# Optimization experiments

Hardware: AMD Instinct MI355X
Metric: run time of the kernel (lower is better)

Reference implementation:

```python
import jax
import jax.numpy as jnp
from jax import lax
import numpy as np

D_MODEL = 1024
BATCH = 32
SEQ = 256
DEPTH = 2
DEC_BATCH = 2
DEC_SEQ = 2048
PAST_LEN = 512

GRID_W = 64
N_BRANCH = 4
BRANCH_W = 256
MLA_HEADS = 4
MLA_Q_LORA = 256
MLA_KV_LORA = 128
MLA_NOPE = 64
MLA_ROPE = 32
MLA_V = 64
MLA_SCALE = (MLA_NOPE + MLA_ROPE) ** -0.5
FNET_GROUPS = 4
FNET_CH = BRANCH_W // FNET_GROUPS
GLA_HEADS = 4
GLA_DK = 32
GLA_DV = 64
GLA_GATE_RANK = 16
GLA_TAU = 16.0
GLA_CHUNK = 64
SWA_HEADS = 4
SWA_KV_HEADS = 2
SWA_GROUP = SWA_HEADS // SWA_KV_HEADS
SWA_HEAD_DIM = 64
SWA_WINDOW = 128
SWA_SCALE = SWA_HEAD_DIM ** -0.5
ATTN_BLOCK = 128
PEER_HEADS = 8
PEER_N_KEYS = 128
PEER_N_EXPERTS = PEER_N_KEYS * PEER_N_KEYS
PEER_KEY_DIM = 256
PEER_HALF = PEER_KEY_DIM // 2
PEER_TOPK = 16
PEER_TOKEN_BLOCK = 128

ROPE_THETA = 10000.0
NORM_EPS = 1e-6
DEEPNORM_ALPHA = (2.0 * DEPTH) ** 0.25
DEEPNORM_BETA = (8.0 * DEPTH) ** -0.25

IN_SPLITS = (
    ('mla_q', MLA_Q_LORA),
    ('mla_kv', MLA_KV_LORA + MLA_ROPE),
    ('fnet', BRANCH_W),
    ('gla_q', GLA_HEADS * GLA_DK),
    ('gla_k', GLA_HEADS * GLA_DK),
    ('gla_v', GLA_HEADS * GLA_DV),
    ('gla_g', BRANCH_W),
    ('gla_af', GLA_GATE_RANK),
    ('gla_ab', GLA_GATE_RANK),
    ('swa_q', SWA_HEADS * SWA_HEAD_DIM),
    ('swa_k', SWA_KV_HEADS * SWA_HEAD_DIM),
    ('swa_v', SWA_KV_HEADS * SWA_HEAD_DIM),
    ('gates', N_BRANCH * D_MODEL),
)
IN_NAMES = tuple(n for n, _ in IN_SPLITS)
IN_OFFSETS = tuple(int(o) for o in np.cumsum([w for _, w in IN_SPLITS])[:-1])
IN_WIDTH = int(sum(w for _, w in IN_SPLITS))


def layer_norm(x, g=None, b=None):
    xf = x.astype(jnp.float32)
    mu = jnp.mean(xf, -1, keepdims=True)
    var = jnp.mean(jnp.square(xf - mu), -1, keepdims=True)
    y = (xf - mu) * lax.rsqrt(var + NORM_EPS)
    if g is not None:
        y = y * g.astype(jnp.float32) + b.astype(jnp.float32)
    return y.astype(x.dtype)


def rms_norm(x, g):
    xf = x.astype(jnp.float32)
    y = xf * lax.rsqrt(jnp.mean(xf * xf, -1, keepdims=True) + NORM_EPS) * g.astype(jnp.float32)
    return y.astype(x.dtype)


def axial_rope(x):
    n = x.shape[-2]
    half = x.shape[-1] // 2
    t = jnp.arange(n)
    rows = (t // GRID_W).astype(jnp.float32)
    cols = (t % GRID_W).astype(jnp.float32)
    freqs = ROPE_THETA ** (-jnp.arange(0, half, 2, dtype=jnp.float32) / half)

    def rot(xa, pos):
        ang = pos[:, None] * freqs[None, :]
        cos, sin = jnp.cos(ang), jnp.sin(ang)
        x1, x2 = xa[..., :half // 2], xa[..., half // 2:]
        return jnp.concatenate([x1 * cos - x2 * sin, x2 * cos + x1 * sin], -1)

    xf = x.astype(jnp.float32)
    return jnp.concatenate([rot(xf[..., :half], rows), rot(xf[..., half:], cols)], -1).astype(x.dtype)


def softmax_with_sink(s, sink):
    if sink is None:
        return jax.nn.softmax(s, -1)
    s_all = jnp.concatenate([s, jnp.broadcast_to(sink, s[..., :1].shape)], -1)
    return jax.nn.softmax(s_all, -1)[..., :-1]


def dense_attention(q, k, v, scale, sink=None):
    b, hk, g, sq, dk = q.shape
    nb = sq // ATTN_BLOCK
    qb = jnp.moveaxis(q.reshape(b, hk, g, nb, ATTN_BLOCK, dk), 3, 0)
    sink_b = None if sink is None else sink.astype(jnp.float32)[None, :, :, None, None]

    def one_block(qi):
        s = jnp.einsum('bhgqd,bhkd->bhgqk', qi, k, preferred_element_type=jnp.float32) * scale
        p = softmax_with_sink(s, sink_b)
        return jnp.einsum('bhgqk,bhkd->bhgqd', p.astype(v.dtype), v)

    o = lax.map(one_block, qb)
    return jnp.moveaxis(o, 0, 3).reshape(b, hk, g, sq, v.shape[-1])


def windowed_attention(q, k, v, k_ctx, v_ctx, sink):
    b, hk, g, s, dh = q.shape
    blk = SWA_WINDOW
    nb = s // blk
    qb = q.reshape(b, hk, g, nb, blk, dh)

    def band(x):
        xp = jnp.pad(x, ((0, 0), (0, 0), (blk, blk), (0, 0))).reshape(b, hk, nb + 2, blk, x.shape[-1])
        return jnp.concatenate([xp[:, :, :-2], xp[:, :, 1:-1], xp[:, :, 2:]], axis=3)

    kb, vb = band(k), band(v)
    qpos = jnp.arange(nb)[:, None] * blk + jnp.arange(blk)[None, :]
    kpos = (jnp.arange(nb)[:, None] - 1) * blk + jnp.arange(3 * blk)[None, :]
    rel = kpos[:, None, :] - qpos[:, :, None]
    valid = (jnp.abs(rel) <= SWA_WINDOW) & (kpos[:, None, :] >= 0) & (kpos[:, None, :] < s)
    s_band = jnp.einsum('bhgnqd,bhnkd->bhgnqk', qb, kb, preferred_element_type=jnp.float32) * SWA_SCALE
    s_band = jnp.where(valid, s_band, -jnp.inf)
    s_ctx = jnp.einsum('bhgnqd,bhld->bhgnql', qb, k_ctx, preferred_element_type=jnp.float32) * SWA_SCALE
    p = softmax_with_sink(jnp.concatenate([s_band, s_ctx], -1),
                          sink.astype(jnp.float32)[None, :, :, None, None, None])
    p_band, p_ctx = p[..., :3 * blk], p[..., 3 * blk:]
    o = (jnp.einsum('bhgnqk,bhnkd->bhgnqd', p_band.astype(v.dtype), vb)
         + jnp.einsum('bhgnql,bhld->bhgnqd', p_ctx.astype(v.dtype), v_ctx))
    return o.reshape(b, hk, g, s, dh)


def gla_scan(q, k, v, log_a, s0):
    b, s, h, dk = q.shape
    dv = v.shape[-1]
    n = s // GLA_CHUNK
    f32 = jnp.float32
    qc, kc, vc, ac = [t.astype(f32).reshape(b, n, GLA_CHUNK, h, t.shape[-1]) for t in (q, k, v, log_a)]
    cum = jnp.cumsum(ac, axis=2)
    causal = jnp.tril(jnp.ones((GLA_CHUNK, GLA_CHUNK), dtype=bool))
    decay = jnp.exp(jnp.minimum(cum[:, :, :, None] - cum[:, :, None, :], 0.0))
    att = jnp.sum(qc[:, :, :, None] * kc[:, :, None, :] * decay, -1)
    att = jnp.where(causal[:, :, None], att, 0.0)
    o_intra = jnp.einsum('bntsh,bnshv->bnthv', att, vc)
    last = cum[:, :, -1:]
    u = jnp.einsum('bnshk,bnshv->bnhkv', kc * jnp.exp(last - cum), vc)
    g = jnp.exp(last[:, :, 0])

    def step(state, xs):
        g_n, u_n = xs
        return g_n[..., None] * state + u_n, state

    s_final, s_in = lax.scan(step, s0.astype(f32), (jnp.moveaxis(g, 1, 0), jnp.moveaxis(u, 1, 0)))
    s_in = jnp.moveaxis(s_in, 0, 1)
    o_inter = jnp.einsum('bnthk,bnhkv->bnthv', qc * jnp.exp(cum), s_in)
    return (o_intra + o_inter).reshape(b, s, h, dv).astype(v.dtype), s_final.astype(v.dtype)


def gla_bidirectional(parts, lp, s0_fwd, s0_bwd):
    b, s, _ = parts['gla_q'].shape
    q = parts['gla_q'].reshape(b, s, GLA_HEADS, GLA_DK) * (GLA_DK ** -0.5)
    k = parts['gla_k'].reshape(b, s, GLA_HEADS, GLA_DK)
    v = parts['gla_v'].reshape(b, s, GLA_HEADS, GLA_DV)

    def log_decay(a_low, w2, b2):
        z = (a_low @ w2 + b2).astype(jnp.float32)
        return (jax.nn.log_sigmoid(z) / GLA_TAU).reshape(b, s, GLA_HEADS, GLA_DK)

    la_f = log_decay(parts['gla_af'], lp['w_gla_a_fwd'], lp['b_gla_a_fwd'])
    la_b = log_decay(parts['gla_ab'], lp['w_gla_a_bwd'], lp['b_gla_a_bwd'])
    o_f, s_f = gla_scan(q, k, v, la_f, s0_fwd)
    flip = lambda t: jnp.flip(t, axis=1)
    o_b, s_b = gla_scan(flip(q), flip(k), flip(v), flip(la_b), s0_bwd)
    o = rms_norm(o_f + flip(o_b), lp['gla_norm']).reshape(b, s, BRANCH_W)
    return o * jax.nn.silu(parts['gla_g']), s_f, s_b


def fourier_mix(f):
    b, s, _ = f.shape
    fg = f.astype(jnp.float32).reshape(b, s, FNET_GROUPS, FNET_CH)
    return jnp.fft.fft2(fg, axes=(1, 3), norm='ortho').real.reshape(b, s, BRANCH_W).astype(f.dtype)


def mla_project(parts, lp, positional):
    b, s, _ = parts['mla_q'].shape
    q = (rms_norm(parts['mla_q'], lp['mla_q_norm']) @ lp['w_uq'])
    q = q.reshape(b, s, MLA_HEADS, MLA_NOPE + MLA_ROPE).transpose(0, 2, 1, 3)
    q_nope, q_rope = q[..., :MLA_NOPE], q[..., MLA_NOPE:]
    ckv = rms_norm(parts['mla_kv'][..., :MLA_KV_LORA], lp['mla_kv_norm'])
    k_rope = parts['mla_kv'][..., MLA_KV_LORA:]
    if positional:
        q_rope = axial_rope(q_rope)
        k_rope = axial_rope(k_rope)
    return jnp.concatenate([q_nope, q_rope], -1), ckv, k_rope


def mla_expand(ckv, k_rope, w_ukv):
    b, s, _ = ckv.shape
    kv = (ckv @ w_ukv).reshape(b, s, MLA_HEADS, MLA_NOPE + MLA_V).transpose(0, 2, 1, 3)
    k_nope, v = kv[..., :MLA_NOPE], kv[..., MLA_NOPE:]
    k = jnp.concatenate([k_nope, jnp.broadcast_to(k_rope[:, None], (b, MLA_HEADS, s, MLA_ROPE))], -1)
    return k, v


def mla_attend(q, k, v):
    o = dense_attention(q[:, :, None], k, v, MLA_SCALE)[:, :, 0]
    b, h, s, dv = o.shape
    return o.transpose(0, 2, 1, 3).reshape(b, s, h * dv)


def swa_project(parts, positional):
    b, s, _ = parts['swa_q'].shape
    q = parts['swa_q'].reshape(b, s, SWA_KV_HEADS, SWA_GROUP, SWA_HEAD_DIM).transpose(0, 2, 3, 1, 4)
    k = parts['swa_k'].reshape(b, s, SWA_KV_HEADS, SWA_HEAD_DIM).transpose(0, 2, 1, 3)
    v = parts['swa_v'].reshape(b, s, SWA_KV_HEADS, SWA_HEAD_DIM).transpose(0, 2, 1, 3)
    if positional:
        q = axial_rope(q)
        k = axial_rope(k)
    return q, k, v


def swa_merge_heads(o):
    b, hk, g, s, dh = o.shape
    return o.transpose(0, 3, 1, 2, 4).reshape(b, s, hk * g * dh)


def merge_branches(branches, gates, lp):
    b, s = branches.shape[:2]
    proj = jnp.einsum('bsnc,ncd->bsnd', branches, lp['w_branch'])
    g = jax.nn.sigmoid(gates.reshape(b, s, N_BRANCH, D_MODEL))
    return jnp.sum(g * proj, axis=2) @ lp['w_out']


def context_mixer(u, lp):
# ... rest of the reference not shown
```

## Files before the change

### kernel.hip

```cpp
#include <hip/hip_runtime.h>
#include <hip/hip_cooperative_groups.h>
#include <cstdio>
#include <cstdint>
namespace cg = cooperative_groups;

#ifndef MULTI
#define MULTI 0
#endif

typedef unsigned short bf16_t;
using bf16x8 = __attribute__((ext_vector_type(8))) short;
using f32x4 = __attribute__((ext_vector_type(4))) float;
using u32x4 = __attribute__((ext_vector_type(4))) unsigned int;

#define T_ALL 12288
#define T_CTX 8192
#define NEG_INF (-__builtin_inff())

__device__ __forceinline__ int tidx() {
  int t = threadIdx.x;
  asm volatile("" : "+v"(t));
  return t;
}
__device__ __forceinline__ bf16_t f2bf(float f) {
// ... 50 lines not shown
constexpr size_t OFF_Cch = OFF_keysbf + (((2ull * 16 * 128 * 128 * 2) + 255ull) & ~255ull);
constexpr size_t OFF_A256 = OFF_Cch + (((128ull * 64 * 2) + 255ull) & ~255ull);
constexpr size_t OFF_A2048 = OFF_A256 + (((256ull * 512 * 2) + 255ull) & ~255ull);
constexpr size_t OFF_mada = OFF_A2048 + (((2048ull * 4096 * 2) + 255ull) & ~255ull);
constexpr size_t OFF_xbuf = OFF_mada + (((2ull * 3 * 6144 * 4) + 255ull) & ~255ull);
constexpr size_t OFF_u = OFF_xbuf + 256ull;
constexpr size_t OFF_hbuf = OFF_u + (((12288ull * 1024 * 2) + 255ull) & ~255ull);
constexpr size_t OFF_gates = OFF_hbuf + (((12288ull * 1984 * 4) + 255ull) & ~255ull);
constexpr size_t OFF_qn = OFF_gates + (((12288ull * 4096 * 2) + 255ull) & ~255ull);
constexpr size_t OFF_ckv_all = OFF_qn + (((12288ull * 256 * 2) + 255ull) & ~255ull);
constexpr size_t OFF_Qa = OFF_ckv_all + (((13312ull * 128 * 2) + 255ull) & ~255ull);
constexpr size_t OFF_Ka_ctx = OFF_Qa + (((12288ull * 384 * 2) + 255ull) & ~255ull);
constexpr size_t OFF_Ka_lat = OFF_Ka_ctx + (((32ull * 4 * 256 * 96 * 2) + 255ull) & ~255ull);
constexpr size_t OFF_Va_ctx = OFF_Ka_lat + (((2ull * 4 * 2560 * 96 * 2) + 255ull) & ~255ull);
constexpr size_t OFF_Va_lat = OFF_Va_ctx + (((32ull * 4 * 256 * 64 * 2) + 255ull) & ~255ull);
constexpr size_t OFF_Qd = OFF_Va_lat + (((2ull * 4 * 2560 * 64 * 2) + 255ull) & ~255ull);
constexpr size_t OFF_Kd_ctx = OFF_Qd + (((12288ull * 256 * 2) + 255ull) & ~255ull);
constexpr size_t OFF_Kd_lat = OFF_Kd_ctx + (((32ull * 2 * 256 * 64 * 2) + 255ull) & ~255ull);
constexpr size_t OFF_Vd_ctx = OFF_Kd_lat + (((2ull * 2 * 2560 * 64 * 2) + 255ull) & ~255ull);
constexpr size_t OFF_Vd_lat = OFF_Vd_ctx + (((32ull * 2 * 256 * 64 * 2) + 255ull) & ~255ull);
constexpr size_t OFF_fnet = OFF_Vd_lat + (((2ull * 2 * 2560 * 64 * 2) + 255ull) & ~255ull);
constexpr size_t OFF_Yt_ctx = OFF_fnet + (((12288ull * 256 * 2) + 255ull) & ~255ull);
constexpr size_t OFF_Yt_lat = OFF_Yt_ctx + (((32ull * 256 * 512 * 2) + 255ull) & ~255ull);
constexpr size_t OFF_br = OFF_Yt_lat + (((2ull * 256 * 4096 * 2) + 255ull) & ~255ull);
constexpr size_t OFF_un = OFF_br + (((12288ull * 1024 * 2) + 255ull) & ~255ull);
constexpr size_t OFF_sin_ = OFF_un + (((1536ull * 2048 * 4) + 255ull) & ~255ull);
constexpr size_t OFF_gn = OFF_sin_ + (((1536ull * 2048 * 4) + 255ull) & ~255ull);
constexpr size_t OFF_pidx = OFF_gn + (((1536ull * 32 * 4) + 255ull) & ~255ull);
constexpr size_t OFF_pw = OFF_pidx + (((12288ull * 128 * 4) + 255ull) & ~255ull);
constexpr size_t OFF_bar = OFF_pw + (((12288ull * 128 * 4) + 255ull) & ~255ull);
constexpr size_t WS_TOTAL_OLD = OFF_pw + (((12288ull * 128 * 4) + 255ull) & ~255ull);
constexpr size_t OFF_tabU = OFF_bar + 16384ull;
constexpr size_t OFF_tabV = OFF_tabU + 2ull * 16384 * 1024;
constexpr size_t WS_TOTAL = OFF_tabV + 2ull * 16384 * 1024;
#define W_tabU ((unsigned char*)(p.ws + OFF_tabU))
#define W_tabV ((unsigned char*)(p.ws + OFF_tabV))
#define W_Wt_in ((bf16_t*)(p.ws + OFF_Wt_in))
#define W_Wt_uq ((bf16_t*)(p.ws + OFF_Wt_uq))
#define W_Wt_ukv ((bf16_t*)(p.ws + OFF_Wt_ukv))
#define W_Wt_br ((bf16_t*)(p.ws + OFF_Wt_br))
#define W_Wt_out ((bf16_t*)(p.ws + OFF_Wt_out))
#define W_Wt_pq ((bf16_t*)(p.ws + OFF_Wt_pq))
#define W_keysbf ((bf16_t*)(p.ws + OFF_keysbf))
#define W_Cch ((bf16_t*)(p.ws + OFF_Cch))
#define W_A256 ((bf16_t*)(p.ws + OFF_A256))
#define W_A2048 ((bf16_t*)(p.ws + OFF_A2048))
#define W_mada ((float*)(p.ws + OFF_mada))
#define W_xbuf ((float*)(p.ws + OFF_xbuf))
#define W_u ((bf16_t*)(p.ws + OFF_u))
#define W_hbuf ((float*)(p.ws + OFF_hbuf))
#define W_gates ((bf16_t*)(p.ws + OFF_gates))
#define W_qn ((bf16_t*)(p.ws + OFF_qn))
#define W_ckv_all ((bf16_t*)(p.ws + OFF_ckv_all))
#define W_Qa ((bf16_t*)(p.ws + OFF_Qa))
#define W_Ka_ctx ((bf16_t*)(p.ws + OFF_Ka_ctx))
#define W_Ka_lat ((bf16_t*)(p.ws + OFF_Ka_lat))
#define W_Va_ctx ((bf16_t*)(p.ws + OFF_Va_ctx))
#define W_Va_lat ((bf16_t*)(p.ws + OFF_Va_lat))
#define W_Qd ((bf16_t*)(p.ws + OFF_Qd))
#define W_Kd_ctx ((bf16_t*)(p.ws + OFF_Kd_ctx))
#define W_Kd_lat ((bf16_t*)(p.ws + OFF_Kd_lat))
#define W_Vd_ctx ((bf16_t*)(p.ws + OFF_Vd_ctx))
#define W_Vd_lat ((bf16_t*)(p.ws + OFF_Vd_lat))
#define W_fnet ((bf16_t*)(p.ws + OFF_fnet))
#define W_Yt_ctx ((bf16_t*)(p.ws + OFF_Yt_ctx))
#define W_Yt_lat ((bf16_t*)(p.ws + OFF_Yt_lat))
#define W_br ((bf16_t*)(p.ws + OFF_br))
#define W_un ((float*)(p.ws + OFF_un))
#define W_sin_ ((float*)(p.ws + OFF_sin_))
#define W_gn ((float*)(p.ws + OFF_gn))
#define W_pidx ((int*)(p.ws + OFF_pidx))
#define W_pw ((float*)(p.ws + OFF_pw))

#define GB_LD 72
#define G_LOAD(RA, RB, KOFF)                                                         \
  _Pragma("unroll") for (int i = 0; i < 4; i++) {                                    \
    int c = tid + i * 256, r = c >> 3, cc = (c & 7) * 8;                             \
    RA[i] = *(const u32x4*)(A + (size_t)r * lda + (KOFF) + cc);                      \
    if (i < NJ) RB[i] = *(const u32x4*)(B + (size_t)r * ldb + (KOFF) + cc);          \
  }
#define G_STORE(RA, RB)                                                              \
  _Pragma("unroll") for (int i = 0; i < 4; i++) {                                    \
    int c = tid + i * 256, r = c >> 3, cc = (c & 7) * 8;                             \
    *(u32x4*)(sa + r * GB_LD + cc) = RA[i];                                          \
    if (i < NJ) *(u32x4*)(sb + r * GB_LD + cc) = RB[i];                              \
  }
#define G_COMPUTE()                                                                  \
  _Pragma("unroll") for (int ks = 0; ks < 2; ks++) {                                 \
    bf16x8 af[4], bfr[NJ];                                                           \
    _Pragma("unroll") for (int i = 0; i < 4; i++)                                    \
      af[i] = *(const bf16x8*)(sa + (wm * 64 + i * 16 + l15) * GB_LD + ks * 32 + l4 * 8); \
    _Pragma("unroll") for (int j = 0; j < NJ; j++)                                   \
      bfr[j] = *(const bf16x8*)(sb + (wn * NJ * 16 + j * 16 + l15) * GB_LD + ks * 32 + l4 * 8); \
    _Pragma("unroll") for (int i = 0; i < 4; i++)                                    \
    _Pragma("unroll") for (int j = 0; j < NJ; j++)                                   \
      acc[i][j] = __builtin_amdgcn_mfma_f32_16x16x32_bf16(af[i], bfr[j], acc[i][j], 0, 0, 0); \
  }
template <int NJ>
__device__ __forceinline__ void gemm_core_t(f32x4 (&acc)[4][NJ], const bf16_t* __restrict__ A, int lda,
                                            const bf16_t* __restrict__ B, int ldb, int K, char* smem) {
  bf16_t* sa = (bf16_t*)smem;
  bf16_t* sb = sa + 128 * GB_LD;
  const int tid = tidx(), lane = tid & 63, w = tid >> 6, wm = w >> 1, wn = w & 1;
  const int l15 = lane & 15, l4 = lane >> 4;
  u32x4 ra0[4], rb0[NJ], ra1[4], rb1[NJ];
  G_LOAD(ra0, rb0, 0);
  if (K > 64) { G_LOAD(ra1, rb1, 64); }
  for (int k0 = 0; k0 < K; k0 += 128) {
    __syncthreads();
    G_STORE(ra0, rb0);
    __syncthreads();
    if (k0 + 128 < K) { G_LOAD(ra0, rb0, k0 + 128); }
    G_COMPUTE();
    if (k0 + 64 < K) {
      __syncthreads();
      G_STORE(ra1, rb1);
      __syncthreads();
      if (k0 + 192 < K) { G_LOAD(ra1, rb1, k0 + 192); }
      G_COMPUTE();
    }
  }
}
#define gemm_core gemm_core_t<4>
#define ZERO_ACC_N(acc, NJ)                                        \
  _Pragma("unroll") for (int i_ = 0; i_ < 4; i_++)                 \
  _Pragma("unroll") for (int j_ = 0; j_ < NJ; j_++) { acc[i_][j_] = f32x4{0.f, 0.f, 0.f, 0.f}; }
#define ZERO_ACC(acc) ZERO_ACC_N(acc, 4)
#define EPI_LOOP_N(acc, m0, n0, NJ, ...)                                                   \
  {                                                                                        \
    const int lane_ = tidx() & 63, w_ = tidx() >> 6, wm_ = w_ >> 1, wn_ = w_ & 1; \
    _Pragma("unroll") for (int i_ = 0; i_ < 4; i_++)                                       \
    _Pragma("unroll") for (int j_ = 0; j_ < NJ; j_++)                                      \
    _Pragma("unroll") for (int r_ = 0; r_ < 4; r_++) {                                     \
      const int m = (m0) + wm_ * 64 + i_ * 16 + (lane_ >> 4) * 4 + r_;                     \
      const int n = (n0) + wn_ * (NJ * 16) + j_ * 16 + (lane_ & 15);                       \
      float v = acc[i_][j_][r_];                                                           \
      __VA_ARGS__                                                                          \
    }                                                                                      \
  }
#define EPI_LOOP(acc, m0, n0, ...) EPI_LOOP_N(acc, m0, n0, 4, __VA_ARGS__)
#define EPI4_LOOP(acc, c0, t0, ...)                                                        \
  {                                                                                        \
    const int lane_ = tidx() & 63, w_ = tidx() >> 6, wm_ = w_ >> 1, wn_ = w_ & 1;           \
    _Pragma("unroll") for (int i_ = 0; i_ < 4; i_++)                                       \
    _Pragma("unroll") for (int j_ = 0; j_ < 4; j_++) {                                     \
      const int col = (c0) + wm_ * 64 + i_ * 16 + (lane_ >> 4) * 4;                        \
      const int tok = (t0) + wn_ * 64 + j_ * 16 + (lane_ & 15);                            \
      const f32x4 v4 = acc[i_][j_];                                                        \
      __VA_ARGS__                                                                          \
    }                                                                                      \
  }

__device__ __forceinline__ void transpose_tile(const float* __restrict__ src, int K, int N, bf16_t* __restrict__ dst, int tile, int ntn,
                               float* sm) {
  int kt = tile / ntn, nt = tile % ntn, k0 = kt * 64, n0 = nt * 64;
  int tx = tidx() & 63, ty = tidx() >> 6;
  __syncthreads();
  for (int i = 0; i < 16; i++) {
    int k = i * 4 + ty, n = n0 + tx;
    sm[k * 65 + tx] = (n < N) ? src[(size_t)(k0 + k) * N + n] : 0.f;
  }
  __syncthreads();
  for (int i = 0; i < 16; i++) {
    int n = i * 4 + ty;
    dst[(size_t)(n0 + n) * K + k0 + tx] = f2bf(sm[tx * 65 + n]);
  }
}

__device__ __forceinline__ void ada_item(const P& p, int item, float* sm) {
  int l = item / 24, cgp = item % 24;
  int lane = tidx() & 63, w = tidx() >> 6;
  const float* W = p.w_ada + (size_t)l * 1024 * 6144 + cgp * 256 + lane * 4;
  float4 a0 = {0, 0, 0, 0}, a1 = {0, 0, 0, 0}, a2 = {0, 0, 0, 0};
#pragma unroll 8
  for (int k = w * 256; k < (w + 1) * 256; k++) {
    float4 wv = *(const float4*)(W + (size_t)k * 6144);
    float c0 = siluf(p.c_ctx[k]), c1 = siluf(p.c[k]), c2 = siluf(p.c[1024 + k]);
    a0.x += c0 * wv.x; a0.y += c0 * wv.y; a0.z += c0 * wv.z; a0.w += c0 * wv.w;
    a1.x += c1 * wv.x; a1.y += c1 * wv.y; a1.z += c1 * wv.z; a1.w += c1 * wv.w;
    a2.x += c2 * wv.x; a2.y += c2 * wv.y; a2.z += c2 * wv.z; a2.w += c2 * wv.w;
  }
  __syncthreads();
  *(float4*)(sm + (w * 3 + 0) * 256 + lane * 4) = a0;
  *(float4*)(sm + (w * 3 + 1) * 256 + lane * 4) = a1;
  *(float4*)(sm + (w * 3 + 2) * 256 + lane * 4) = a2;
  __syncthreads();
  for (int o = tidx(); o < 768; o += 256) {
    int r = o >> 8, col = o & 255;
    float s = sm[(0 * 3 + r) * 256 + col] + sm[(1 * 3 + r) * 256 + col] + sm[(2 * 3 + r) * 256 + col] +
              sm[(3 * 3 + r) * 256 + col];
    W_mada[(l * 3 + r) * 6144 + cgp * 256 + col] = s + p.b_ada[l * 6144 + cgp * 256 + col];
  }
}

__device__ __forceinline__ void dft_seq_fill(bf16_t* dst, int S, int item) {
  float inv = rsqrtf((float)S);
  size_t base = (size_t)item * 2048;
  for (int e = 0; e < 8; e++) {
    size_t idx = base + e * 256 + tidx();
    int k = (int)(idx / (2 * S)), col = (int)(idx % (2 * S));
    int s = col < S ? col : col - S;
    int mm = (k * s) & (S - 1);
    float rev = (float)mm / (float)S;
    float v = col < S ? __builtin_amdgcn_cosf(rev) : -__builtin_amdgcn_sinf(rev);
    dst[idx] = f2bf(v * inv);
  }
}

#define PEER_U_SCALE 64.f
#define PEER_V_SCALE 16.f
__device__ __forceinline__ void tab_convert_item(const P& p, int item) {
  int l = item >> 12, isv = (item >> 11) & 1, sub = item & 2047;
  const float* src = (isv ? p.peer_v : p.peer_u) + (size_t)l * 16384 * 1024 + (size_t)sub * 8192;
  unsigned char* dst = (isv ? W_tabV : W_tabU) + (size_t)l * 16384 * 1024 + (size_t)sub * 8192;
  const float sc = isv ? PEER_V_SCALE : PEER_U_SCALE;
  int tid = tidx();
  float4 tt[8];
#pragma unroll
  for (int e = 0; e < 8; e++) tt[e] = *(const float4*)(src + (e * 256 + tid) * 4);
#pragma unroll
  for (int e = 0; e < 8; e++) {
    float4 t = tt[e];
    int pk = __builtin_amdgcn_cvt_pk_fp8_f32(t.x * sc, t.y * sc, 0, false);
    pk = __builtin_amdgcn_cvt_pk_fp8_f32(t.z * sc, t.w * sc, pk, true);
    *(int*)(dst + (e * 256 + tid) * 4) = pk;
  }
}

__device__ __forceinline__ void phase_prep(const P& p, char* smem) {
  float* sm = (float*)smem;
  const int nb = gridDim.x;
  const int J_ADA = 48;
  const int J_IN = 2 * 16 * 96;
  const int J_UQ = 2 * 4 * 6;
  const int J_UKV = 2 * 2 * 8;
  const int J_BR = 2 * 4 * 4 * 16;
  const int J_OUT = 2 * 16 * 16;
  const int J_PQ = 2 * 16 * 32;
  const int J_KEYS = 256;
  const int J_CCH = 4;
  const int J_A256 = 64;
  const int J_A2048 = 4096;
  const int J_TAB = 8192;
  const int total = J_ADA + J_IN + J_UQ + J_UKV + J_BR + J_OUT + J_PQ + J_KEYS + J_CCH + J_A256 + J_A2048 + J_TAB;
  for (int it0 = blockIdx.x; it0 < total; it0 += nb) {
    int it = it0;
    if (it < J_ADA) { ada_item(p, it, sm); continue; }
    it -= J_ADA;
    if (it < J_IN) { int l = it / 1536, t = it % 1536; transpose_tile(p.w_in + (size_t)l * 1024 * 6080, 1024, 6080, W_Wt_in + (size_t)l * 6144 * 1024, t, 96, sm); continue; }
    it -= J_IN;
    if (it < J_UQ) { int l = it / 24, t = it % 24; transpose_tile(p.w_uq + (size_t)l * 256 * 384, 256, 384, W_Wt_uq + (size_t)l * 384 * 256, t, 6, sm); continue; }
    it -= J_UQ;
    if (it < J_UKV) { int l = it / 16, t = it % 16; transpose_tile(p.w_ukv + (size_t)l * 128 * 512, 128, 512, W_Wt_ukv + (size_t)l * 512 * 128, t, 8, sm); continue; }
    it -= J_UKV;
    if (it < J_BR) { int lb = it / 64, t = it % 64; transpose_tile(p.w_branch + (size_t)lb * 256 * 1024, 256, 1024, W_Wt_br + (size_t)lb * 1024 * 256, t, 16, sm); continue; }
    it -= J_BR;
    if (it < J_OUT) { int l = it / 256, t = it % 256; transpose_tile(p.w_out + (size_t)l * 1024 * 1024, 1024, 1024, W_Wt_out + (size_t)l * 1024 * 1024, t, 16, sm); continue; }
    it -= J_OUT;
    if (it < J_PQ) { int l = it / 512, t = it % 512; transpose_tile(p.w_peer_q + (size_t)l * 1024 * 2048, 1024, 2048, W_Wt_pq + (size_t)l * 2048 * 1024, t, 32, sm); continue; }
    it -= J_PQ;
    if (it < J_KEYS) {
      size_t base = (size_t)it * 2048;
      float kv_[8];
#pragma unroll
      for (int e = 0; e < 8; e++) kv_[e] = p.peer_keys[base + e * 256 + tidx()];
#pragma unroll
      for (int e = 0; e < 8; e++) W_keysbf[base + e * 256 + tidx()] = f2bf(kv_[e]);
      continue;
    }
    it -= J_KEYS;
    if (it < J_CCH) {
      for (int e = 0; e < 8; e++) {
        int idx = it * 2048 + e * 256 + tidx();
        int n = idx >> 6, c = idx & 63;
        int j = n & 63;
        float rev = (float)((j * c) & 63) / 64.f;
        float v = n < 64 ? __builtin_amdgcn_cosf(rev) : __builtin_amdgcn_sinf(rev);
        W_Cch[idx] = f2bf(v * 0.125f);
      }
      continue;
    }
    it -= J_CCH;
    if (it < J_A256) { dft_seq_fill(W_A256, 256, it); continue; }
    it -= J_A256;
    if (it < J_A2048) { dft_seq_fill(W_A2048, 2048, it); continue; }
    it -= J_A2048;
    tab_convert_item(p, it);
  }
}

__device__ __forceinline__ void load_row16(const float* row, int lane, float (&v)[16]) {
#pragma unroll
  for (int q = 0; q < 4; q++) {
    float4 t = *(const float4*)(row + q * 256 + lane * 4);
    v[q * 4 + 0] = t.x; v[q * 4 + 1] = t.y; v[q * 4 + 2] = t.z; v[q * 4 + 3] = t.w;
  }
}
__device__ __forceinline__ void store_row16(float* row, int lane, const float (&v)[16]) {
#pragma unroll
  for (int q = 0; q < 4; q++) *(float4*)(row + q * 256 + lane * 4) = float4{v[q * 4], v[q * 4 + 1], v[q * 4 + 2], v[q * 4 + 3]};
}
__device__ __forceinline__ void ln16(float (&v)[16]) {
  float s = 0;
#pragma unroll
  for (int i = 0; i < 16; i++) s += v[i];
  s = wsum(s);
  float mu = s * (1.f / 1024.f);
  float q = 0;
#pragma unroll
  for (int i = 0; i < 16; i++) { v[i] -= mu; q += v[i] * v[i]; }
  q = wsum(q);
  float rs = rsqrtf(q * (1.f / 1024.f) + 1e-6f);
#pragma unroll
  for (int i = 0; i < 16; i++) v[i] *= rs;
}
__device__ __forceinline__ void modulate_store(const float (&v)[16], const float* sh, const float* sc, bf16_t* dst, int lane) {
#pragma unroll
  for (int q = 0; q < 4; q++) {
    float4 a = *(const float4*)(sc + q * 256 + lane * 4);
    float4 b = *(const float4*)(sh + q * 256 + lane * 4);
    ushort4 o;
    o.x = f2bf(v[q * 4 + 0] * (1.f + a.x) + b.x);
    o.y = f2bf(v[q * 4 + 1] * (1.f + a.y) + b.y);
    o.z = f2bf(v[q * 4 + 2] * (1.f + a.z) + b.z);
    o.w = f2bf(v[q * 4 + 3] * (1.f + a.w) + b.w);
    *(ushort4*)(dst + q * 256 + lane * 4) = o;
  }
}
__device__ __forceinline__ void affine16(float (&v)[16], const float* g, const float* b, int lane) {
#pragma unroll
  for (int q = 0; q < 4; q++) {
    float4 a = *(const float4*)(g + q * 256 + lane * 4);
    float4 c = *(const float4*)(b + q * 256 + lane * 4);
    v[q * 4 + 0] = v[q * 4 + 0] * a.x + c.x;
    v[q * 4 + 1] = v[q * 4 + 1] * a.y + c.y;
    v[q * 4 + 2] = v[q * 4 + 2] * a.z + c.z;
    v[q * 4 + 3] = v[q * 4 + 3] * a.w + c.w;
  }
}
__device__ __forceinline__ const float* x_in_row(const P& p, int l, int g) {
  if (l == 0) return g < T_CTX ? p.x_prompt + (size_t)g * 1024 : p.x_sample + (size_t)(g - T_CTX) * 1024;
  return p.out + (size_t)g * 1024;
}
__device__ __forceinline__ float* x_out_row(const P& p, int l, int g) {
  return p.out + (size_t)g * 1024;
}

__device__ __forceinline__ void phase_ln0(const P& p) {
  int lane = tidx() & 63, w = tidx() >> 6;
  for (int it = blockIdx.x; it < T_ALL / 4; it += gridDim.x) {
    int g = it * 4 + w;
    float v[16];
    load_row16(x_in_row(p, 0, g), lane, v);
    ln16(v);
    const float* m = W_mada + (0 * 3 + cond_row(g)) * 6144;
    modulate_store(v, m, m + 1024, W_u + (size_t)g * 1024, lane);
  }
}

__device__ __forceinline__ void phase_win(const P& p, int l, char* smem) {
  const bf16_t* Wt = W_Wt_in + (size_t)l * 6144 * 1024;
  for (int tile = blockIdx.x; tile < 96 * 48; tile += gridDim.x) {
    int mt = tile / 48, nt = tile % 48, m0 = mt * 128, n0 = nt * 128;
    f32x4 acc[4][4];
    ZERO_ACC(acc);
    gemm_core(acc, Wt + (size_t)n0 * 1024, 1024, W_u + (size_t)m0 * 1024, 1024, 1024, smem);
    EPI4_LOOP(acc, n0, m0, {
      if (col < 1984) *(float4*)(W_hbuf + (size_t)tok * 1984 + col) = float4{v4[0], v4[1], v4[2], v4[3]};
      else if (col < 6080) {
        ushort4 o_; o_.x = f2bf(sigmf(v4[0])); o_.y = f2bf(sigmf(v4[1])); o_.z = f2bf(sigmf(v4[2])); o_.w = f2bf(sigmf(v4[3]));
        *(ushort4*)(W_gates + (size_t)tok * 4096 + (col - 1984)) = o_;
      }
    });
  }
}

__device__ __forceinline__ void rope_cs(float pos, int i, float inv_hp, float& cs, float& sn) {
  float freq = exp2f(-(float)i * inv_hp * 13.287712379549449f);
  float a = pos * freq;
  sn = __sinf(a);
  cs = __cosf(a);
}

__device__ __forceinline__ void phase_post(const P& p, int l) {
  int lane = tidx() & 63, w = tidx() >> 6;
  for (int it = blockIdx.x; it < 13312 / 4; it += gridDim.x) {
    int g = it * 4 + w;
    if (g < T_ALL) {
      const bool lat = g >= T_CTX;
      int b, s;
      if (!lat) { b = g >> 8; s = g & 255; } else { b = (g - T_CTX) >> 11; s = (g - T_CTX) & 2047; }
      const float* h = W_hbuf + (size_t)g * 1984;
      const float prow = (float)(s >> 6), pcol = (float)(s & 63);
      const float4 pl_q = *(const float4*)(h + lane * 4);
      const float2 pl_c = *(const float2*)(h + 256 + lane * 2);
      const float pl_kr1 = h[384 + ((lane >> 3) & 1) * 16 + (lane & 7)], pl_kr2 = h[384 + ((lane >> 3) & 1) * 16 + 8 + (lane & 7)];
      const float4 pl_f = *(const float4*)(h + 416 + lane * 4);
      float pl_sq1[2], pl_sq2[2];
#pragma unroll
      for (int jj = 0; jj < 2; jj++) {
        int pi = lane + 64 * jj, hq = pi >> 5, pp = (pi >> 4) & 1, i = pi & 15;
        pl_sq1[jj] = h[1472 + hq * 64 + pp * 32 + i]; pl_sq2[jj] = h[1472 + hq * 64 + pp * 32 + 16 + i];
      }
      const float pl_sk1 = h[1728 + (lane >> 5) * 64 + ((lane >> 4) & 1) * 32 + (lane & 15)];
      const float pl_sk2 = h[1728 + (lane >> 5) * 64 + ((lane >> 4) & 1) * 32 + 16 + (lane & 15)];
      const float2 pl_v = *(const float2*)(h + 1856 + lane * 2);
      {
        float4 t = pl_q;
// ... 459 lines not shown
#pragma unroll
    for (int dir = 0; dir < 2; dir++) {
      int n = dir ? nch - 1 - c : c;
      int item = ((cbase + n) * 4 + h) * 2 + dir;
      const float* sin = W_sin_ + (size_t)item * 2048 + (w * 8) * 64 + lane;
#pragma unroll
      for (int j = 0; j < 8; j++) sinv[dir][j] = sin[j * 64];
    }
    float gpre[4][4];
#pragma unroll
    for (int r = 0; r < 4; r++)
#pragma unroll
      for (int jn = 0; jn < 4; jn++) gpre[r][jn] = W_hbuf[(size_t)(tb + c * 64 + w * 16 + l4 * 4 + r) * 1984 + 1184 + h * 64 + jn * 16 + l15];
    __syncthreads();
    gla_store_vt(vr, w, lane, sVt);
#pragma unroll
    for (int dir = 0; dir < 2; dir++) {
      float cs[8], tot[8];
      gla_cum_regs(smem, dir ? alb : alf, h, dir, w, lane, cs, tot);
      if (dir) __syncthreads();
      {
        float qq[8] = {q0.x, q0.y, q0.z, q0.w, q1.x, q1.y, q1.z, q1.w};
        float kk[8] = {k0.x, k0.y, k0.z, k0.w, k1.x, k1.y, k1.z, k1.w};
        bf16x8 qv, kv, sv;
#pragma unroll
        for (int j = 0; j < 8; j++) {
          float cm = __shfl(cs[j], 32);
          qv[j] = (short)f2bf(qq[j] * 0.17677669529663687f * __expf(cs[j] - cm));
          kv[j] = (short)f2bf(kk[j] * __expf(cm - cs[j]));
          sv[j] = (short)f2bf(sinv[dir][j] * __expf(cm));
        }
        *(bf16x8*)(sQe + lane * 40 + w * 8) = qv;
        *(bf16x8*)(sKe + lane * 40 + w * 8) = kv;
        *(bf16x8*)(sSt + lane * 40 + w * 8) = sv;
      }
      __syncthreads();
      bf16x8 qa = *(const bf16x8*)(sQe + (w * 16 + l15) * 40 + l4 * 8);
#pragma unroll
      for (int jc = 0; jc < 4; jc++) {
        bf16x8 kb = *(const bf16x8*)(sKe + (jc * 16 + l15) * 40 + l4 * 8);
        f32x4 sacc = __builtin_amdgcn_mfma_f32_16x16x32_bf16(qa, kb, f32x4{0.f, 0.f, 0.f, 0.f}, 0, 0, 0);
#pragma unroll
        for (int r = 0; r < 4; r++) {
          int trow = w * 16 + l4 * 4 + r, scol = jc * 16 + l15;
          bool keep = dir ? (scol >= trow) : (scol <= trow);
          sAtt[trow * 72 + scol] = f2bf(keep ? sacc[r] : 0.f);
        }
      }
      __syncthreads();
#pragma unroll
      for (int ks = 0; ks < 2; ks++) {
        bf16x8 aa = *(const bf16x8*)(sAtt + (w * 16 + l15) * 72 + ks * 32 + l4 * 8);
#pragma unroll
        for (int jn = 0; jn < 4; jn++) {
          bf16x8 vb = *(const bf16x8*)(sVt + (jn * 16 + l15) * 72 + ks * 32 + l4 * 8);
          o[jn] = __builtin_amdgcn_mfma_f32_16x16x32_bf16(aa, vb, o[jn], 0, 0, 0);
        }
      }
#pragma unroll
      for (int jn = 0; jn < 4; jn++) {
        bf16x8 sb = *(const bf16x8*)(sSt + (jn * 16 + l15) * 40 + l4 * 8);
        o[jn] = __builtin_amdgcn_mfma_f32_16x16x32_bf16(qa, sb, o[jn], 0, 0, 0);
      }
    }
#pragma unroll
    for (int r = 0; r < 4; r++) {
      float ss = o[0][r] * o[0][r] + o[1][r] * o[1][r] + o[2][r] * o[2][r] + o[3][r] * o[3][r];
      ss += DPP_F(ss, ss, 0xB1, 0xf);
      ss += DPP_F(ss, ss, 0x4E, 0xf);
      ss += DPP_F(ss, ss, 0x141, 0xf);
      ss += DPP_F(ss, ss, 0x140, 0xf);
      float rs = rsqrtf(ss * (1.f / 64.f) + 1e-6f);
      int tk = tb + c * 64 + w * 16 + l4 * 4 + r;
      const float* grow = W_hbuf + (size_t)tk * 1984 + 1184 + h * 64;
      bf16_t* dst = W_br + (size_t)tk * 1024 + 512 + h * 64;
#pragma unroll
      for (int jn = 0; jn < 4; jn++) {
        int vcol = jn * 16 + l15;
        float val = o[jn][r] * rs * p.gla_norm[l * 64 + vcol];
        dst[vcol] = f2bf(val * siluf(gpre[r][jn]));
      }
    }
  }
}

__device__ __forceinline__ void phase_mixers(const P& p, int l, char* smem) {
  const int N_MLAL = 256, N_DFTL = 64, N_SWAL = 256, N_MLAC = 512, N_SWAC = 512, N_DFTC = 128, N_G1 = 1536;
  const int total = N_MLAL + N_DFTL + N_SWAL + N_MLAC + N_SWAC + N_DFTC + N_G1;
  gla_stage_w2(p, l, smem);
  for (int r_ = 0; r_ * (int)gridDim.x < total; r_++) {
    int it0 = r_ * gridDim.x + ((r_ & 1) ? (gridDim.x - 1 - blockIdx.x) : blockIdx.x);
    if (it0 >= total) continue;
    int it = it0;
    int type;
    bool lat = false;
    if (it < N_MLAL) { type = 0; lat = true; }
    else if ((it -= N_MLAL) < N_DFTL) { type = 2; lat = true; }
    else if ((it -= N_DFTL) < N_SWAL) { type = 1; lat = true; }
    else if ((it -= N_SWAL) < N_MLAC) { type = 0; }
    else if ((it -= N_MLAC) < N_SWAC) { type = 1; }
    else if ((it -= N_SWAC) < N_DFTC) { type = 2; }
    else { it -= N_DFTC; type = 3; }
#ifdef DUPTYPE
    for (int rep_ = 0; rep_ < ((type == (DUPTYPE & 3) && (int)lat == (DUPTYPE >> 2)) ? 2 : 1); rep_++)
#endif
    if (type == 0) {
      int qt, h, b, Sk;
      size_t tok0;
      if (lat) { qt = it & 31; h = (it >> 5) & 3; b = it >> 7; tok0 = T_CTX + b * 2048; Sk = 2560; }
      else { qt = it & 3; h = (it >> 2) & 3; b = it >> 4; tok0 = b * 256; Sk = 256; }
      const bf16_t* Kp = (lat ? W_Ka_lat : W_Ka_ctx) + (size_t)(b * 4 + h) * Sk * 96;
      const bf16_t* Vp = (lat ? W_Va_lat : W_Va_ctx) + (size_t)(b * 4 + h) * Sk * 64;
      attn_item<96>(W_Qa + tok0 * 384 + h * 96, 384, Kp, Vp, W_br + tok0 * 1024 + h * 64, qt * 64, Sk, 0, -1,
                    0.10206207261596575f, false, 0.f, smem);
    } else if (type == 1) {
      int qt, hq, b, Sk, nctx, W;
      size_t tok0;
      if (lat) { qt = it & 31; hq = (it >> 5) & 3; b = it >> 7; tok0 = T_CTX + b * 2048; Sk = 2560; nctx = 512; W = 128; }
      else { qt = it & 3; hq = (it >> 2) & 3; b = it >> 4; tok0 = b * 256; Sk = 256; nctx = 0; W = -1; }
      int kv = hq >> 1;
      const bf16_t* Kp = (lat ? W_Kd_lat : W_Kd_ctx) + (size_t)(b * 2 + kv) * Sk * 64;
      const bf16_t* Vp = (lat ? W_Vd_lat : W_Vd_ctx) + (size_t)(b * 2 + kv) * Sk * 64;
      attn_item<64>(W_Qd + tok0 * 256 + hq * 64, 256, Kp, Vp, W_br + tok0 * 1024 + 768 + hq * 64, qt * 64, Sk, nctx, W,
                    0.125f, true, p.swa_sink[l * 4 + hq], smem);
    } else if (type == 2) {
      int nt = it & 1, mt, b, S;
      size_t tok0;
      if (lat) { mt = (it >> 1) & 15; b = it >> 5; S = 2048; tok0 = T_CTX + b * 2048; }
      else { mt = (it >> 1) & 1; b = it >> 2; S = 256; tok0 = b * 256; }
      const bf16_t* Ap = (lat ? W_A2048 : W_A256) + (size_t)mt * 128 * 2 * S;
      const bf16_t* Bp = (lat ? W_Yt_lat : W_Yt_ctx) + (size_t)(b * 256 + nt * 128) * 2 * S;
      f32x4 acc[4][4];
      ZERO_ACC(acc);
      gemm_core(acc, Ap, 2 * S, Bp, 2 * S, 2 * S, smem);
      EPI_LOOP(acc, mt * 128, nt * 128, { W_br[(tok0 + m) * 1024 + 256 + n] = f2bf(v); });
    } else {
      gla_g1_item(p, l, it, smem);
    }
  }
}

#define EPI4_LOOP_N(acc, c0, t0, NJ, ...)                                                  \
  {                                                                                        \
    const int lane_ = tidx() & 63, w_ = tidx() >> 6, wm_ = w_ >> 1, wn_ = w_ & 1;           \
    _Pragma("unroll") for (int i_ = 0; i_ < 4; i_++)                                       \
    _Pragma("unroll") for (int j_ = 0; j_ < NJ; j_++) {                                    \
      const int col = (c0) + wm_ * 64 + i_ * 16 + (lane_ >> 4) * 4;                        \
      const int tok = (t0) + wn_ * (NJ * 16) + j_ * 16 + (lane_ & 15);                     \
      const f32x4 v4 = acc[i_][j_];                                                        \
      __VA_ARGS__                                                                          \
    }                                                                                      \
  }
__device__ __forceinline__ void phase_merge(const P& p, int l, char* smem) {
  for (int tile = blockIdx.x; tile < 192 * 8; tile += gridDim.x) {
    int tt = tile >> 3, nt = tile & 7, t0 = tt * 64, n0 = nt * 128;
    f32x4 tot[4][2];
    ZERO_ACC_N(tot, 2);
    for (int b = 0; b < 4; b++) {
      f32x4 acc[4][2];
      ZERO_ACC_N(acc, 2);
      gemm_core_t<2>(acc, W_Wt_br + ((size_t)(l * 4 + b) * 1024 + n0) * 256, 256, W_br + (size_t)t0 * 1024 + b * 256, 1024, 256, smem);
      EPI4_LOOP_N(acc, n0, t0, 2, {
        ushort4 g_ = *(const ushort4*)(W_gates + (size_t)tok * 4096 + b * 1024 + col);
        tot[i_][j_][0] += bf2f(g_.x) * v4[0]; tot[i_][j_][1] += bf2f(g_.y) * v4[1];
        tot[i_][j_][2] += bf2f(g_.z) * v4[2]; tot[i_][j_][3] += bf2f(g_.w) * v4[3];
      });
    }
    EPI4_LOOP_N(tot, n0, t0, 2, {
      ushort4 o_; o_.x = f2bf(v4[0]); o_.y = f2bf(v4[1]); o_.z = f2bf(v4[2]); o_.w = f2bf(v4[3]);
      *(ushort4*)(W_u + (size_t)tok * 1024 + col) = o_;
    });
  }
}

__device__ __forceinline__ void phase_wout(const P& p, int l, char* smem) {
  float* r = W_hbuf;
  const float alpha = 1.4142135623730951f;
  for (int tile = blockIdx.x; tile < 96 * 8; tile += gridDim.x) {
    int mt = tile >> 3, nt = tile & 7, m0 = mt * 128, n0 = nt * 128;
    f32x4 acc[4][4];
    ZERO_ACC(acc);
    gemm_core(acc, W_Wt_out + ((size_t)l * 1024 + n0) * 1024, 1024, W_u + (size_t)m0 * 1024, 1024, 1024, smem);
    const float* g1 = W_mada + (l * 3 + cond_row(m0)) * 6144 + 2048;
    {
      const int lane_ = tidx() & 63, w_ = tidx() >> 6, wm_ = w_ >> 1, wn_ = w_ & 1;
#pragma unroll
      for (int ih = 0; ih < 2; ih++) {
        float4 xv[8];
#pragma unroll
        for (int q = 0; q < 8; q++) {
          int i_ = ih * 2 + (q >> 2), j_ = q & 3;
          int col = n0 + wm_ * 64 + i_ * 16 + (lane_ >> 4) * 4, tok = m0 + wn_ * 64 + j_ * 16 + (lane_ & 15);
          xv[q] = *(const float4*)(x_in_row(p, l, tok) + col);
        }
#pragma unroll
        for (int q = 0; q < 8; q++) {
          int i_ = ih * 2 + (q >> 2), j_ = q & 3;
          int col = n0 + wm_ * 64 + i_ * 16 + (lane_ >> 4) * 4, tok = m0 + wn_ * 64 + j_ * 16 + (lane_ & 15);
          float4 gv = *(const float4*)(g1 + col);
          f32x4 v4 = acc[i_][j_];
          *(float4*)(r + (size_t)tok * 1024 + col) = float4{alpha * xv[q].x + gv.x * v4[0], alpha * xv[q].y + gv.y * v4[1], alpha * xv[q].z + gv.z * v4[2], alpha * xv[q].w + gv.w * v4[3]};
        }
      }
    }
  }
}

__device__ __forceinline__ void phase_ln_mid(const P& p, int l) {
  int lane = tidx() & 63, w = tidx() >> 6;
  const float* r = W_hbuf;
  for (int it = blockIdx.x; it < T_ALL / 4; it += gridDim.x) {
    int g = it * 4 + w;
    float v[16];
    load_row16(r + (size_t)g * 1024, lane, v);
    ln16(v);
    affine16(v, p.ln1_g + l * 1024, p.ln1_b + l * 1024, lane);
    store_row16(x_out_row(p, l, g), lane, v);
    ln16(v);
    const float* m = W_mada + (l * 3 + cond_row(g)) * 6144;
    modulate_store(v, m + 3072, m + 4096, W_u + (size_t)g * 1024, lane);
  }
}

__device__ __forceinline__ void phase_pq(const P& p, int l, char* smem) {
  float* sc = (float*)W_gates;
  bf16_t* sa = (bf16_t*)smem;
  const int tid = tidx(), lane = tid & 63, w = tid >> 6, wm = w >> 1, wn = w & 1, l15 = lane & 15, l4 = lane >> 4;
  for (int tile = blockIdx.x; tile < 96 * 16; tile += gridDim.x) {
    int mt = tile >> 4, hp = tile & 15, m0 = mt * 128, n0 = hp * 128;
    f32x4 acc[4][4];
    ZERO_ACC(acc);
    gemm_core(acc, W_Wt_pq + ((size_t)l * 2048 + n0) * 1024, 1024, W_u + (size_t)m0 * 1024, 1024, 1024, smem);
    __syncthreads();
    {
      bf16_t* sB = sa + 128 * GB_LD * (1 + wm);
#pragma unroll
      for (int i = 0; i < 4; i++)
#pragma unroll
        for (int j = 0; j < 4; j++) {
          ushort4 o_;
          o_.x = f2bf(acc[i][j][0]); o_.y = f2bf(acc[i][j][1]); o_.z = f2bf(acc[i][j][2]); o_.w = f2bf(acc[i][j][3]);
          *(ushort4*)(sB + (wn * 64 + j * 16 + l15) * GB_LD + i * 16 + l4 * 4) = o_;
        }
    }
    f32x4 acc2[4][4];
    ZERO_ACC(acc2);
    const bf16_t* keys = W_keysbf + (size_t)(l * 16 + hp) * 128 * 128;
#pragma unroll
    for (int kh = 0; kh < 2; kh++) {
      u32x4 rk[4];
#pragma unroll
      for (int i = 0; i < 4; i++) { int c = tid + i * 256, r = c >> 3, cc = (c & 7) * 8; rk[i] = *(const u32x4*)(keys + r * 128 + kh * 64 + cc); }
      if (kh) __syncthreads();
#pragma unroll
      for (int i = 0; i < 4; i++) { int c = tid + i * 256, r = c >> 3, cc = (c & 7) * 8; *(u32x4*)(sa + r * GB_LD + cc) = rk[i]; }
      __syncthreads();
      const bf16_t* sBk = sa + 128 * GB_LD * (1 + kh);
#pragma unroll
      for (int ks = 0; ks < 2; ks++) {
        bf16x8 af[4], bfr[4];
#pragma unroll
        for (int i = 0; i < 4; i++) af[i] = *(const bf16x8*)(sa + (wm * 64 + i * 16 + l15) * GB_LD + ks * 32 + l4 * 8);
#pragma unroll
        for (int j = 0; j < 4; j++) bfr[j] = *(const bf16x8*)(sBk + (wn * 64 + j * 16 + l15) * GB_LD + ks * 32 + l4 * 8);
#pragma unroll
        for (int i = 0; i < 4; i++)
#pragma unroll
          for (int j = 0; j < 4; j++) acc2[i][j] = __builtin_amdgcn_mfma_f32_16x16x32_bf16(af[i], bfr[j], acc2[i][j], 0, 0, 0);
      }
    }
    EPI_LOOP(acc2, 0, m0, { sc[((size_t)(hp * 128 + m)) * T_ALL + n] = v; });
  }
}

__device__ __forceinline__ void phase_scores(const P& p, int l, char* smem) {}

__device__ __forceinline__ int f2sort(float x) { int b = __float_as_int(x); return b ^ ((b >> 31) & 0x7fffffff); }
__device__ __forceinline__ float sort2f(int s) { return __int_as_float(s ^ ((s >> 31) & 0x7fffffff)); }
__device__ __forceinline__ void bitonic_sort16_desc(int (&a)[16]) {
#pragma unroll
  for (int k = 2; k <= 16; k <<= 1)
#pragma unroll
    for (int j = k >> 1; j > 0; j >>= 1)
#pragma unroll
      for (int i = 0; i < 16; i++) {
        int l_ = i ^ j;
        if (l_ > i) {
          int hi = max(a[i], a[l_]), lo = min(a[i], a[l_]);
          if ((i & k) == 0) { a[i] = hi; a[l_] = lo; } else { a[i] = lo; a[l_] = hi; }
        }
      }
}
__device__ __forceinline__ void merge_top16(int (&T)[16], const int (&S)[16]) {
#pragma unroll
  for (int i = 0; i < 16; i++) T[i] = max(T[i], S[15 - i]);
#pragma unroll
  for (int j = 8; j > 0; j >>= 1)
#pragma unroll
    for (int i = 0; i < 16; i++) {
      int l_ = i ^ j;
      if (l_ > i) { int hi = max(T[i], T[l_]), lo = min(T[i], T[l_]); T[i] = hi; T[l_] = lo; }
    }
}
__device__ __forceinline__ void top16_col(const float* src, int (&L)[16]) {
#pragma unroll 1
  for (int k0 = 0; k0 < 128; k0 += 16) {
    float xv[16];
#pragma unroll
    for (int k = 0; k < 16; k++) xv[k] = src[(size_t)(k0 + k) * T_ALL];
    int S[16];
#pragma unroll
    for (int k = 0; k < 16; k++) S[k] = (f2sort(xv[k]) & ~127) | (127 - (k0 + k));
    bitonic_sort16_desc(S);
    if (k0 == 0) {
#pragma unroll
      for (int k = 0; k < 16; k++) L[k] = S[k];
    } else {
      merge_top16(L, S);
    }
// ... 364 lines not shown
```

Measured before the change: 2.801 ms.

## Fuse four branch GEMMs in merge phase into one pipelined K loop

The transposed w_branch weights are now laid out as one 1024x1024 matrix per layer, with the four branches concatenated along K. phase_merge then runs a single continuous double-buffered GEMM over K=1024 instead of four separate 256-K GEMMs, each with its own prologue and drain. At every 256-K segment boundary it applies the gate multiply into the running total and resets the accumulator. Gate loads are issued early so their latency overlaps the segment's compute. This removes per-branch pipeline fill and drain overhead at the cost of a more complex inline loop that depends on the G_LOAD, G_STORE and G_COMPUTE macros.

```diff
diff --git a/kernel.hip b/kernel.hip
--- a/kernel.hip
+++ b/kernel.hip
@@ -226,7 +226,8 @@
   }
 
 __device__ __forceinline__ void transpose_tile(const float* __restrict__ src, int K, int N, bf16_t* __restrict__ dst, int tile, int ntn,
-                               float* sm) {
+                               float* sm, int ldd = 0) {
+  if (ldd == 0) ldd = K;
   int kt = tile / ntn, nt = tile % ntn, k0 = kt * 64, n0 = nt * 64;
   int tx = tidx() & 63, ty = tidx() >> 6;
   __syncthreads();
@@ -237,7 +238,7 @@
   __syncthreads();
   for (int i = 0; i < 16; i++) {
     int n = i * 4 + ty;
-    dst[(size_t)(n0 + n) * K + k0 + tx] = f2bf(sm[tx * 65 + n]);
+    dst[(size_t)(n0 + n) * ldd + k0 + tx] = f2bf(sm[tx * 65 + n]);
   }
 }
 
@@ -327,7 +328,7 @@
     it -= J_UQ;
     if (it < J_UKV) { int l = it / 16, t = it % 16; transpose_tile(p.w_ukv + (size_t)l * 128 * 512, 128, 512, W_Wt_ukv + (size_t)l * 512 * 128, t, 8, sm); continue; }
     it -= J_UKV;
-    if (it < J_BR) { int lb = it / 64, t = it % 64; transpose_tile(p.w_branch + (size_t)lb * 256 * 1024, 256, 1024, W_Wt_br + (size_t)lb * 1024 * 256, t, 16, sm); continue; }
+    if (it < J_BR) { int lb = it / 64, t = it % 64; transpose_tile(p.w_branch + (size_t)lb * 256 * 1024, 256, 1024, W_Wt_br + (size_t)(lb >> 2) * 1024 * 1024 + (lb & 3) * 256, t, 16, sm, 1024); continue; }
     it -= J_BR;
     if (it < J_OUT) { int l = it / 256, t = it % 256; transpose_tile(p.w_out + (size_t)l * 1024 * 1024, 1024, 1024, W_Wt_out + (size_t)l * 1024 * 1024, t, 16, sm); continue; }
     it -= J_OUT;
@@ -1093,19 +1094,57 @@
     }                                                                                      \
   }
 __device__ __forceinline__ void phase_merge(const P& p, int l, char* smem) {
+  constexpr int NJ = 2;
+  bf16_t* sa = (bf16_t*)smem;
+  bf16_t* sb = sa + 128 * GB_LD;
+  const int tid = tidx(), lane = tid & 63, w = tid >> 6, wm = w >> 1, wn = w & 1;
+  const int l15 = lane & 15, l4 = lane >> 4;
   for (int tile = blockIdx.x; tile < 192 * 8; tile += gridDim.x) {
     int tt = tile >> 3, nt = tile & 7, t0 = tt * 64, n0 = nt * 128;
-    f32x4 tot[4][2];
+    const bf16_t* A = W_Wt_br + ((size_t)l * 1024 + n0) * 1024;
+    const bf16_t* B = W_br + (size_t)t0 * 1024;
+    const int lda = 1024, ldb = 1024, K = 1024;
+    f32x4 tot[4][2], acc[4][2];
     ZERO_ACC_N(tot, 2);
-    for (int b = 0; b < 4; b++) {
-      f32x4 acc[4][2];
-      ZERO_ACC_N(acc, 2);
-      gemm_core_t<2>(acc, W_Wt_br + ((size_t)(l * 4 + b) * 1024 + n0) * 256, 256, W_br + (size_t)t0 * 1024 + b * 256, 1024, 256, smem);
-      EPI4_LOOP_N(acc, n0, t0, 2, {
-        ushort4 g_ = *(const ushort4*)(W_gates + (size_t)tok * 4096 + b * 1024 + col);
-        tot[i_][j_][0] += bf2f(g_.x) * v4[0]; tot[i_][j_][1] += bf2f(g_.y) * v4[1];
-        tot[i_][j_][2] += bf2f(g_.z) * v4[2]; tot[i_][j_][3] += bf2f(g_.w) * v4[3];
-      });
+    ZERO_ACC_N(acc, 2);
+    u32x4 ra0[4], rb0[NJ], ra1[4], rb1[NJ];
+    G_LOAD(ra0, rb0, 0);
+    G_LOAD(ra1, rb1, 64);
+    ushort4 gl[4][2];
+    for (int k0 = 0; k0 < K; k0 += 128) {
+      const bool seg_end = (k0 & 128) != 0;
+      const int bidx = k0 >> 8;
+      if (seg_end) {
+#pragma unroll
+        for (int i_ = 0; i_ < 4; i_++)
+#pragma unroll
+          for (int j_ = 0; j_ < 2; j_++) {
+            int col = n0 + wm * 64 + i_ * 16 + l4 * 4, tok = t0 + wn * 32 + j_ * 16 + l15;
+            gl[i_][j_] = *(const ushort4*)(W_gates + (size_t)tok * 4096 + bidx * 1024 + col);
+          }
+      }
+      __syncthreads();
+      G_STORE(ra0, rb0);
+      __syncthreads();
+      if (k0 + 128 < K) { G_LOAD(ra0, rb0, k0 + 128); }
+      G_COMPUTE();
+      __syncthreads();
+      G_STORE(ra1, rb1);
+      __syncthreads();
+      if (k0 + 192 < K) { G_LOAD(ra1, rb1, k0 + 192); }
+      G_COMPUTE();
+      if (seg_end) {
+#pragma unroll
+        for (int i_ = 0; i_ < 4; i_++)
+#pragma unroll
+          for (int j_ = 0; j_ < 2; j_++) {
+            tot[i_][j_][0] += bf2f(gl[i_][j_].x) * acc[i_][j_][0];
+            tot[i_][j_][1] += bf2f(gl[i_][j_].y) * acc[i_][j_][1];
+            tot[i_][j_][2] += bf2f(gl[i_][j_].z) * acc[i_][j_][2];
+            tot[i_][j_][3] += bf2f(gl[i_][j_].w) * acc[i_][j_][3];
+            acc[i_][j_] = f32x4{0.f, 0.f, 0.f, 0.f};
+          }
+      }
     }
     EPI4_LOOP_N(tot, n0, t0, 2, {
       ushort4 o_; o_.x = f2bf(v4[0]); o_.y = f2bf(v4[1]); o_.z = f2bf(v4[2]); o_.w = f2bf(v4[3]);
```

New measurement: 2.780 ms. Within noise of the previous version (-0.7%).
